# Optimization experiments

Measured on AMD Instinct MI355X. Metric: run time of the kernel, lower is better.

Reference implementation:

```python
"""Hybrid conditioned decoder trunk: DEPTH layers, each with a parallel head-group token mixer
(differential attention | Conformer convolution module | short gated convolution | multi-scale causal pooling)
sharing ONE combined input projection and ONE output projection, then a squared-ReLU MLP.
Every sub-layer is pre-RMSNorm + adaLN shift/scale/gate from a per-sequence conditioning vector c.

Inputs:  x (BATCH, SEQ, D_MODEL) float32, c (BATCH, D_MODEL) float32, per-layer weights stacked on a leading DEPTH axis.
Output:  (BATCH, SEQ, D_MODEL).
"""
import math
import jax, jax.numpy as jnp
from jax import lax
import numpy as np

D_MODEL = 1024
BATCH = 8
SEQ = 2048
DEPTH = 4

MIX_WIDTH = D_MODEL
GROUP_WIDTH = MIX_WIDTH // 4
ATTN_HEADS = 4
ATTN_QK_DIM = GROUP_WIDTH // ATTN_HEADS // 2
ATTN_V_DIM = 2 * ATTN_QK_DIM
Q_BLOCK = 128
CONF_KERNEL = 31
SHORT_KERNEL = 3
POOL_WINDOWS = (2, 4, 8, 16)
POOL_GROUPS = len(POOL_WINDOWS)
POOL_GROUP_DIM = GROUP_WIDTH // POOL_GROUPS
D_FF = 4 * D_MODEL
EPS = 1e-6
N_MOD = 6

A_QK = ATTN_HEADS * 2 * ATTN_QK_DIM
A_V = ATTN_HEADS * ATTN_V_DIM
B_IN = 2 * GROUP_WIDTH
C_IN = 3 * GROUP_WIDTH
D_IN = GROUP_WIDTH
IN_WIDTH = 2 * A_QK + A_V + B_IN + C_IN + D_IN
IN_SPLITS = (A_QK, 2 * A_QK, 2 * A_QK + A_V, 2 * A_QK + A_V + B_IN, 2 * A_QK + A_V + B_IN + C_IN)


def rms_norm(x, g):
    xf = x.astype(jnp.float32)
    y = xf * lax.rsqrt(jnp.mean(xf * xf, axis=-1, keepdims=True) + EPS)
    return (y * g.astype(jnp.float32)).astype(x.dtype)


def layer_norm(x, g, b):
    xf = x.astype(jnp.float32)
    mu = jnp.mean(xf, axis=-1, keepdims=True)
    var = jnp.mean(jnp.square(xf - mu), axis=-1, keepdims=True)
    y = (xf - mu) * lax.rsqrt(var + EPS)
    return (y * g.astype(jnp.float32) + b.astype(jnp.float32)).astype(x.dtype)


def causal_dwconv(x, w):
    k = w.shape[0]
    ch = x.shape[-1]
    return lax.conv_general_dilated(
        x, w[:, None, :].astype(x.dtype), window_strides=(1,), padding=[(k - 1, 0)],
        dimension_numbers=('NWC', 'WIO', 'NWC'), feature_group_count=ch)


def diff_attention(q, k, v, lam_p, q_g, k_g, sub_g, lam_init):
    b, s, _ = q.shape
    q = rms_norm(q.reshape(b, s, ATTN_HEADS, 2, ATTN_QK_DIM), q_g).transpose(0, 2, 3, 1, 4)
    k = rms_norm(k.reshape(b, s, ATTN_HEADS, 2, ATTN_QK_DIM), k_g).transpose(0, 2, 3, 1, 4)
    v = v.reshape(b, s, ATTN_HEADS, ATTN_V_DIM).transpose(0, 2, 1, 3)
    lp = lam_p.astype(jnp.float32)
    lam = jnp.exp(jnp.sum(lp[0] * lp[1])) - jnp.exp(jnp.sum(lp[2] * lp[3])) + lam_init
    scale = ATTN_QK_DIM ** -0.5
    nb = s // Q_BLOCK
    qb = jnp.moveaxis(q.reshape(b, ATTN_HEADS, 2, nb, Q_BLOCK, ATTN_QK_DIM), 3, 0)
    starts = jnp.arange(nb) * Q_BLOCK
    kpos = jnp.arange(s)

    def block(args):
        qi, st = args
        sc = jnp.einsum('bhmqd,bhmkd->bhmqk', qi, k).astype(jnp.float32) * scale
        mask = kpos[None, :] <= (st + jnp.arange(Q_BLOCK))[:, None]
        p = jax.nn.softmax(jnp.where(mask, sc, -jnp.inf), axis=-1)
        a = p[:, :, 0] - lam * p[:, :, 1]
        return jnp.einsum('bhqk,bhkd->bhqd', a.astype(v.dtype), v)

    out = lax.map(block, (qb, starts))
    out = jnp.moveaxis(out, 0, 2).reshape(b, ATTN_HEADS, s, ATTN_V_DIM)
    out = rms_norm(out, sub_g) * (1.0 - lam_init)
    return out.transpose(0, 2, 1, 3).reshape(b, s, ATTN_HEADS * ATTN_V_DIM)


def conformer_conv(u, dw_w, dw_b, ln_g, ln_b):
    val, gate = jnp.split(u, 2, axis=-1)
    h = val * jax.nn.sigmoid(gate)
    h = causal_dwconv(h, dw_w) + dw_b
    return jax.nn.silu(layer_norm(h, ln_g, ln_b))


def short_gated_conv(u, w):
    bg, cg, xc = jnp.split(u, 3, axis=-1)
    return bg * causal_dwconv(cg * xc, w)


def multiscale_pool(u, w_pool, scale):
    b, s, _ = u.shape
    xf = u.reshape(b, s, POOL_GROUPS, POOL_GROUP_DIM).astype(jnp.float32)
    cs = jnp.concatenate([jnp.zeros((b, 1, POOL_GROUPS, POOL_GROUP_DIM), jnp.float32),
                          jnp.cumsum(xf, axis=1)], axis=1)
    t = np.arange(s)
    pooled = []
    for g, w in enumerate(POOL_WINDOWS):
        lo = np.maximum(t + 1 - w, 0)
        cnt = jnp.asarray(np.minimum(t + 1, w).astype(np.float32))
        pooled.append((cs[:, 1:, g] - cs[:, lo, g]) / cnt[None, :, None])
    y = (jnp.stack(pooled, axis=2) - xf).astype(u.dtype)
    y = jnp.einsum('bsgc,gcd->bsgd', y, w_pool)
    return y.reshape(b, s, GROUP_WIDTH) * scale


def setup_inputs(seed: int = 0) -> dict:
    key = jax.random.key(seed)
    ks = jax.random.split(key, 24)
    f32 = jnp.float32
    nrm = lambda k, shape, sd: jax.random.normal(k, shape, f32) * sd
    L = DEPTH
    return {
        'x': nrm(ks[0], (BATCH, SEQ, D_MODEL), 1.0),
        'c': nrm(ks[1], (BATCH, D_MODEL), 1.0),
        'w_ada': nrm(ks[2], (L, D_MODEL, N_MOD * D_MODEL), D_MODEL ** -0.5),
        'b_ada': nrm(ks[3], (L, N_MOD * D_MODEL), 0.02),
        'norm1_g': 1.0 + nrm(ks[4], (L, D_MODEL), 0.02),
        'norm2_g': 1.0 + nrm(ks[5], (L, D_MODEL), 0.02),
        'w_in': nrm(ks[6], (L, D_MODEL, IN_WIDTH), D_MODEL ** -0.5),
        'w_out': nrm(ks[7], (L, MIX_WIDTH, D_MODEL), MIX_WIDTH ** -0.5),
        'q_norm_g': 1.0 + nrm(ks[8], (L, ATTN_QK_DIM), 0.02),
        'k_norm_g': 1.0 + nrm(ks[9], (L, ATTN_QK_DIM), 0.02),
        'lam_params': nrm(ks[10], (L, 4, ATTN_QK_DIM), 0.1),
        'attn_sub_g': 1.0 + nrm(ks[11], (L, ATTN_V_DIM), 0.02),
        'conf_dw_w': nrm(ks[12], (L, CONF_KERNEL, GROUP_WIDTH), CONF_KERNEL ** -0.5),
        'conf_dw_b': nrm(ks[13], (L, GROUP_WIDTH), 0.02),
        'conf_ln_g': 1.0 + nrm(ks[14], (L, GROUP_WIDTH), 0.02),
        'conf_ln_b': nrm(ks[15], (L, GROUP_WIDTH), 0.02),
        'short_conv_w': nrm(ks[16], (L, SHORT_KERNEL, GROUP_WIDTH), SHORT_KERNEL ** -0.5),
        'pool_w': nrm(ks[17], (L, POOL_GROUPS, POOL_GROUP_DIM, POOL_GROUP_DIM), POOL_GROUP_DIM ** -0.5),
        'pool_scale': 1.0 + nrm(ks[18], (L, GROUP_WIDTH), 0.1),
        'w_ff1': nrm(ks[19], (L, D_MODEL, D_FF), D_MODEL ** -0.5),
        'w_ff2': nrm(ks[20], (L, D_FF, D_MODEL), D_FF ** -0.5),
    }


def reference(x, c, w_ada, b_ada, norm1_g, norm2_g, w_in, w_out, q_norm_g, k_norm_g, lam_params,
              attn_sub_g, conf_dw_w, conf_dw_b, conf_ln_g, conf_ln_b, short_conv_w, pool_w, pool_scale,
              w_ff1, w_ff2):
    c_act = jax.nn.silu(c)
    for l in range(DEPTH):
        lam_init = 0.8 - 0.6 * math.exp(-0.3 * l)
        mod = (c_act @ w_ada[l] + b_ada[l])[:, None, :]
        sh1, sc1, g1, sh2, sc2, g2 = jnp.split(mod, N_MOD, axis=-1)
        h = rms_norm(x, norm1_g[l]) * (1.0 + sc1) + sh1
        proj = h @ w_in[l]
        qa, ka, va, ub, uc, ud = jnp.split(proj, IN_SPLITS, axis=-1)
        ya = diff_attention(qa, ka, va, lam_params[l], q_norm_g[l], k_norm_g[l], attn_sub_g[l], lam_init)
        yb = conformer_conv(ub, conf_dw_w[l], conf_dw_b[l], conf_ln_g[l], conf_ln_b[l])
        yc = short_gated_conv(uc, short_conv_w[l])
        yd = multiscale_pool(ud, pool_w[l], pool_scale[l])
        mix = jnp.concatenate([ya, yb, yc, yd], axis=-1) @ w_out[l]
        x = x + g1 * mix
        h = rms_norm(x, norm2_g[l]) * (1.0 + sc2) + sh2
        x = x + g2 * (jnp.square(jax.nn.relu(h @ w_ff1[l])) @ w_ff2[l])
    return x
```

## Files before the change

### kernel.hip

```cpp
#include <hip/hip_runtime.h>
#include <cstdio>
#include <cstdint>
#include <cmath>
namespace pg8 {
#define PG8_LAS __attribute__((address_space(3)))
typedef unsigned short bf16_t;
typedef short bf16x8 __attribute__((ext_vector_type(8)));
typedef float f32x4 __attribute__((ext_vector_type(4)));
typedef unsigned u32x4 __attribute__((ext_vector_type(4)));
constexpr int BM = 256, BK = 64, HALF = 128, HTB = HALF * BK * 2  , STAGE_BYTES = 8 * HTB, NXCD = 8, WGM = 8;

__host__ __device__ __forceinline__ int lds_byte(int r, int c) { const int st = (r >> 4) * 2 + (c >> 5), rr = r & 15, cc = c & 31, ob = rr * 64 + cc * 2; return st * 1024 + (ob ^ (((ob >> 9) & 1) << 5)); }
__host__ __device__ __forceinline__ void stage_rc(int b, int& R, int& C) { const int st = b / 1024, sb = b % 1024, swz = sb ^ (((sb >> 9) & 1) << 5); R = (st >> 1) * 16 + swz / 64; C = (st & 1) * 32 + (swz % 64) / 2; }
__host__ __device__ __forceinline__ int perm32(int rho) { const int n = rho >> 4, i = rho & 15; return 8 * (i >> 2) + 4 * n + (i & 3); }

struct Unit { int pm, pn; };
struct Gemm { const bf16_t* A; const bf16_t* Bt; int M, N, K; };

struct StaticOrder {
    int nM, nN, nwg, G, c;
    __host__ __device__ void init(int M, int N, int G_, int c_) { nM = M / BM; nN = N / BM; nwg = nM * nN; G = G_; c = c_; }
    __host__ __device__ bool next(int i, Unit& u) const {
        const long L = (long)i * G + c; if (L >= nwg) return false;
        int wgid = (int)L; { const int q = nwg / NXCD, r = nwg % NXCD, xcd = wgid % NXCD, off = wgid / NXCD; wgid = (xcd < r ? xcd * (q + 1) : r * (q + 1) + (xcd - r) * q) + off; }
// ... 233 lines not shown
#ifndef PREP_UPFRONT
#define PREP_UPFRONT 1
#endif

constexpr size_t MiB = 1u << 20;
constexpr size_t WS_CTL = 0, CTL_ZERO_BYTES = 1 * MiB;
constexpr size_t WS_MOD = 1 * MiB;
constexpr size_t WS_BIAS1 = 2 * MiB;
constexpr size_t WS_BIAS2 = 3 * MiB;
constexpr size_t WS_SSQ1 = 4 * MiB, WS_SSQ2 = 5 * MiB;
constexpr size_t WS_WT = 8 * MiB;
constexpr size_t WT_IN = 0, WT_OUT = (size_t)NIN * DM * 2, WT_FF1 = WT_OUT + (size_t)DM * DM * 2, WT_FF2 = WT_FF1 + (size_t)FF * DM * 2, WT_LAYER = WT_FF2 + (size_t)FF * DM * 2;
constexpr size_t WS_HA = WS_WT + DEPTH * WT_LAYER;
constexpr size_t WS_XB = WS_HA + (size_t)M * DM * 2;
constexpr size_t WS_PROJ = WS_XB + (size_t)M * DM * 2;
constexpr size_t WS_MIX = WS_PROJ + (size_t)M * NIN * 2;
constexpr size_t WS_HID = WS_PROJ;
constexpr size_t WS_END = WS_HID + (size_t)M * FF * 2;
static_assert(WT_LAYER == (size_t)(NIN + DM + FF + FF) * DM * 2 && WS_HA % 256 == 0 && WS_PROJ % 256 == 0 && WS_MIX % 256 == 0 && WS_HID % 256 == 0 && WS_MIX + (size_t)M * DM * 2 <= WS_END, "ws map");
constexpr int CW_BAR = 4096;

constexpr int RING_OFF = 0, RING_BYTES = 131072;
constexpr int LDSCTL_OFF = RING_BYTES, MISC_OFF = LDSCTL_OFF + 320;
constexpr int RT_OFF = LDSCTL_OFF + 512;
constexpr int LDS_BYTES = 147456;
static_assert(RT_OFF + 8 * 256 * 4 <= LDS_BYTES, "LDS map");

#define GAS __attribute__((address_space(1)))
#define LAS __attribute__((address_space(3)))
typedef unsigned short bf16;
typedef unsigned v4u __attribute__((ext_vector_type(4)));
typedef unsigned v2u __attribute__((ext_vector_type(2)));
typedef float f32x4 __attribute__((ext_vector_type(4)));
typedef float f32x2 __attribute__((ext_vector_type(2)));
typedef short bf16x8 __attribute__((ext_vector_type(8)));
typedef short s16x4 __attribute__((ext_vector_type(4)));
typedef GAS unsigned gu32;
#define RLX_AGENT __ATOMIC_RELAXED, __HIP_MEMORY_SCOPE_AGENT
#define LDS_WAIT() asm volatile("s_waitcnt lgkmcnt(0)" ::: "memory")
#define VM_WAIT() asm volatile("s_waitcnt vmcnt(0)" ::: "memory")
__device__ __forceinline__ unsigned f2bf(float f) { unsigned u = __builtin_bit_cast(unsigned, f); return (u + 0x7fffu + ((u >> 16) & 1u)) >> 16; }
__device__ __forceinline__ unsigned pk2(float lo, float hi) { return f2bf(lo) | (f2bf(hi) << 16); }
__device__ __forceinline__ float bflo(unsigned v) { return __builtin_bit_cast(float, v << 16); }
__device__ __forceinline__ float bfhi(unsigned v) { return __builtin_bit_cast(float, v & 0xffff0000u); }
__device__ __forceinline__ float wave_sum(float v) {
#pragma unroll
    for (int o = 1; o < 64; o <<= 1) v += __shfl_xor(v, o);
    return v;
}
__device__ __forceinline__ float wave_max(float v) {
#pragma unroll
    for (int o = 1; o < 64; o <<= 1) v = fmaxf(v, __shfl_xor(v, o));
    return v;
}
__device__ __forceinline__ float sigmoidf_(float v) { return 1.0f / (1.0f + __expf(-v)); }

#define XB_TMO      128
#define XB_XCNT(j)  (256  + 64 * (j))
#define XB_XSUB(j)  (1280 + 64 * (j))
#define XB_XGEN(j)  (2304 + 64 * (j))
#define XB_TOP      3328
#define XB_TOPGEN   3392
#define XCD_BAR_WORDS 3456
#define XB_SPIN_CAP (1u << 18)

__device__ __forceinline__ unsigned xb_ld(unsigned* p)              { return __hip_atomic_load(p, __ATOMIC_RELAXED, __HIP_MEMORY_SCOPE_AGENT); }
__device__ __forceinline__ unsigned xb_add(unsigned* p, unsigned v) { return __hip_atomic_fetch_add(p, v, __ATOMIC_RELAXED, __HIP_MEMORY_SCOPE_AGENT); }
__device__ __forceinline__ unsigned xb_xcc_id() { return (unsigned)__builtin_amdgcn_s_getreg((3 << 11) | 20) & 0xFu; }
#define XB_SPIN(cond, bar) do { unsigned _sp = 0; while (cond) { __builtin_amdgcn_s_sleep(1); \
    if ((++_sp & 255u) == 0u) { if (xb_ld(&(bar)[XB_TMO])) break; if (_sp > XB_SPIN_CAP) { atomicAdd(&(bar)[XB_TMO], 1u); break; } } } } while (0)

struct XcdBarrier { unsigned* bar; unsigned x; volatile LAS unsigned* st; };

__device__ __forceinline__ XcdBarrier xcd_barrier_post(unsigned* bar, volatile LAS unsigned* st) {
    XcdBarrier b; b.bar = bar; b.x = xb_xcc_id(); b.st = st;
    if (threadIdx.x == 0) (void)xb_add(&bar[XB_XCNT(b.x)], 1u);
    return b;
}
__device__ __forceinline__ void xcd_barrier_complete(unsigned* bar, unsigned x, unsigned& nloc, unsigned& nx) {
    const unsigned G = gridDim.x * gridDim.y * gridDim.z;
    unsigned sum, cnt, mine, sp = 0u;
    for (;;) {
        sum = 0u; cnt = 0u; mine = 0u;
#pragma unroll
        for (unsigned j = 0; j < 16; ++j) { const unsigned c = xb_ld(&bar[XB_XCNT(j)]); sum += c; cnt += (c > 0u) ? 1u : 0u; mine = (j == x) ? c : mine; }
        if (sum == G) break;
        __builtin_amdgcn_s_sleep(1);
        if ((++sp & 255u) == 0u) { if (xb_ld(&bar[XB_TMO])) break; if (sp > XB_SPIN_CAP) { atomicAdd(&bar[XB_TMO], 1u); break; } }
    }
    nloc = mine > 0u ? mine : 1u; nx = cnt > 0u ? cnt : 1u;
}
__device__ __forceinline__ void xcd_barrier(const XcdBarrier& b) {
    asm volatile("s_waitcnt vmcnt(0)" ::: "memory");
    __syncthreads();
    if (threadIdx.x == 0) {
        unsigned* bar = b.bar;
        __builtin_amdgcn_s_waitcnt(0);
        unsigned nloc = b.st[0], nx = b.st[1];
        if (nloc == 0u) { xcd_barrier_complete(bar, b.x, nloc, nx); b.st[0] = nloc; b.st[1] = nx; }
        const unsigned old = xb_add(&bar[XB_XSUB(b.x)], 1u);
        const unsigned gen = old / nloc;
        if (old + 1u == (gen + 1u) * nloc) {
            __builtin_amdgcn_fence(__ATOMIC_RELEASE, "agent");
            asm volatile("s_waitcnt vmcnt(0)" ::: "memory");
            const unsigned og = xb_add(&bar[XB_TOP], 1u);
            const unsigned tg = og / nx;
            if (og + 1u == (tg + 1u) * nx) xb_add(&bar[XB_TOPGEN], 1u);
            else XB_SPIN(xb_ld(&bar[XB_TOPGEN]) == tg, bar);
            __builtin_amdgcn_fence(__ATOMIC_ACQUIRE, "agent");
            xb_add(&bar[XB_XGEN(b.x)], 1u);
            asm volatile("s_waitcnt vmcnt(0)" ::: "memory");
        } else {
            XB_SPIN(xb_ld(&bar[XB_XGEN(b.x)]) == gen, bar);
            __builtin_amdgcn_fence(__ATOMIC_ACQUIRE, "agent");
            asm volatile("s_waitcnt vmcnt(0)" ::: "memory");
        }
    }
    __syncthreads();
}

struct Frame {
    LAS unsigned char* lds;
    volatile LAS unsigned* MISC;
    gu32* ctl;
    int tid, lane, wave;
    int vcu, G;
    const float *x, *c, *w_ada, *b_ada, *n1g, *n2g, *w_in, *w_out, *qng, *kng, *lamp, *subg, *cdw, *cdb, *clg, *clb, *scw, *poolw, *poolsc, *w_ff1, *w_ff2;
    float* out;
    unsigned char* ws;
    float *MOD, *BIAS1, *BIAS2, *SSQ1, *SSQ2;
    bf16 *HA, *XB, *PROJ, *MIX, *HID;
};
__device__ __forceinline__ bf16* wt_ptr(const Frame& F, int l, size_t off) { return (bf16*)(F.ws + WS_WT + (size_t)l * WT_LAYER + off); }

__device__ __forceinline__ void mod_item(Frame& F, int l, int strip) {
    const int j0 = strip * 32, tid = F.tid;
    LAS float* cact = (LAS float*)(F.lds);
    LAS float* red = (LAS float*)(F.lds + 32768);
    for (int i = tid; i < 8192; i += NWAVES * 64) { const int b = i >> 10, k = i & 1023; const float v = F.c[b * 1024 + k]; cact[k * 8 + b] = v * sigmoidf_(v); }
    __syncthreads();
    {
        const int col4 = tid & 7, kp = tid >> 3;
        const float* wp = F.w_ada + ((size_t)l * 1024 + kp * 16) * NMOD + j0 + col4 * 4;
        f32x4 w[16];
#pragma unroll
        for (int k = 0; k < 16; ++k) w[k] = *(const f32x4*)(wp + (size_t)k * NMOD);
        f32x4 acc[8];
#pragma unroll
        for (int b = 0; b < 8; ++b) acc[b] = (f32x4){0.f, 0.f, 0.f, 0.f};
#pragma unroll
        for (int k = 0; k < 16; ++k) {
            const LAS f32x4* ca = (const LAS f32x4*)(cact + (kp * 16 + k) * 8);
            const f32x4 c0 = ca[0], c1 = ca[1];
            acc[0] += w[k] * c0[0]; acc[1] += w[k] * c0[1]; acc[2] += w[k] * c0[2]; acc[3] += w[k] * c0[3];
            acc[4] += w[k] * c1[0]; acc[5] += w[k] * c1[1]; acc[6] += w[k] * c1[2]; acc[7] += w[k] * c1[3];
        }
#pragma unroll
        for (int b = 0; b < 8; ++b) *(LAS f32x4*)(red + (kp * 8 + b) * 32 + col4 * 4) = acc[b];
    }
    __syncthreads();
    if (tid < 256) { const int b = tid >> 5, cc = tid & 31; float s = F.b_ada[l * NMOD + j0 + cc];
#pragma unroll 16
        for (int kp = 0; kp < 64; ++kp) s += red[(kp * 8 + b) * 32 + cc];
        F.MOD[((size_t)l * 8 + b) * NMOD + j0 + cc] = s; }
    __syncthreads();
}
constexpr int TS = 260;
__device__ __forceinline__ void transpose_item(Frame& F, const float* W, int K, int N, bf16* WT, int kb, int nb, const float* Wp, const float* psc, int mode = 0) {
    const int k0 = 64 * kb, n0 = 256 * nb, lane = F.lane, wv = F.wave;
    LAS float* tile = (LAS float*)(F.lds);
    {
        f32x4 v[8];
#pragma unroll
        for (int i = 0; i < 8; ++i) v[i] = *(const f32x4*)(W + (size_t)(k0 + 8 * wv + i) * N + n0 + 4 * lane);
#pragma unroll
        for (int i = 0; i < 8; ++i) { if (psc) v[i] = v[i] * psc[8 * wv + i]; if (mode < 3) *(LAS f32x4*)(tile + (8 * wv + i) * TS + 4 * lane) = v[i]; else asm volatile("" :: "v"(v[i])); }
    }
    LDS_WAIT(); __syncthreads();
    if (mode >= 2) return;
    if (Wp) {
        typedef float f32x4_t __attribute__((ext_vector_type(4)));
        const int li = lane & 15, lk = lane >> 4;
        f32x4_t acc[4][2];
#pragma unroll
        for (int ct = 0; ct < 4; ++ct) { acc[ct][0] = (f32x4_t){0.f, 0.f, 0.f, 0.f}; acc[ct][1] = acc[ct][0]; }
#pragma unroll 4
        for (int d0 = 0; d0 < 64; d0 += 4) {
            const float b0 = tile[(d0 + lk) * TS + 32 * wv + li], b1 = tile[(d0 + lk) * TS + 32 * wv + 16 + li];
#pragma unroll
            for (int ct = 0; ct < 4; ++ct) { const float a = Wp[(16 * ct + li) * 64 + d0 + lk];
                acc[ct][0] = __builtin_amdgcn_mfma_f32_16x16x4f32(a, b0, acc[ct][0], 0, 0, 0); acc[ct][1] = __builtin_amdgcn_mfma_f32_16x16x4f32(a, b1, acc[ct][1], 0, 0, 0); }
        }
        LDS_WAIT(); __syncthreads();
#pragma unroll
        for (int ct = 0; ct < 4; ++ct)
#pragma unroll
            for (int r = 0; r < 4; ++r) { tile[(16 * ct + 4 * lk + r) * TS + 32 * wv + li] = acc[ct][0][r]; tile[(16 * ct + 4 * lk + r) * TS + 32 * wv + 16 + li] = acc[ct][1][r]; }
        LDS_WAIT(); __syncthreads();
    }
    {
        const int n = 32 * wv + (lane & 31), ch = lane >> 5;
#pragma unroll
        for (int j = 0; j < 4; ++j) { const int c = 4 * ch + j; const LAS float* s = tile + (8 * c) * TS + n;
            v4u o; o.x = pk2(s[0 * TS], s[1 * TS]); o.y = pk2(s[2 * TS], s[3 * TS]); o.z = pk2(s[4 * TS], s[5 * TS]); o.w = pk2(s[6 * TS], s[7 * TS]);
            if (mode == 0) *(GAS v4u*)(WT + (size_t)(n0 + n) * K + k0 + 8 * c) = o; else asm volatile("" :: "v"(o)); }
    }
    LDS_WAIT(); __syncthreads();
}
__device__ __forceinline__ void prep_layer(Frame& F, int L, int rank, int nranks, int what = 3) {
    constexpr int I_MOD = NMOD / 32, I_IN = (DM / 64) * (NIN / 256), I_OUT = (DM / 64) * (DM / 256), I_1 = (DM / 64) * (FF / 256), I_2 = (FF / 64) * (DM / 256), I_ALL = I_MOD + I_IN + I_OUT + I_1 + I_2;
    const int l = L;
#pragma unroll 1
    for (int it = rank; it < I_ALL; it += nranks) {
        int r = it;
        if (r < I_MOD) { if (what & 1) mod_item(F, l, r); continue; } r -= I_MOD;
        if (!(what & 2)) continue;
        if (r < I_IN) { transpose_item(F, F.w_in + (size_t)l * DM * NIN, DM, NIN, wt_ptr(F, l, WT_IN), r / (NIN / 256), r % (NIN / 256), nullptr, nullptr, what >> 2); continue; } r -= I_IN;
        if (r < I_OUT) { const int kb = r / 4, nb = r % 4;
            if (kb < 12) transpose_item(F, F.w_out + (size_t)l * DM * DM, DM, DM, wt_ptr(F, l, WT_OUT), kb, nb, nullptr, nullptr, what >> 2);
            else transpose_item(F, F.w_out + (size_t)l * DM * DM, DM, DM, wt_ptr(F, l, WT_OUT), kb, nb, F.poolw + ((size_t)l * 4 + (kb - 12)) * 4096, F.poolsc + l * 256 + 64 * (kb - 12), what >> 2);
            continue; } r -= I_OUT;
        if (r < I_1) { transpose_item(F, F.w_ff1 + (size_t)l * DM * FF, DM, FF, wt_ptr(F, l, WT_FF1), r / (FF / 256), r % (FF / 256), nullptr, nullptr, what >> 2); continue; } r -= I_1;
        transpose_item(F, F.w_ff2 + (size_t)l * FF * DM, FF, DM, wt_ptr(F, l, WT_FF2), r / 4, r % 4, nullptr, nullptr, what >> 2);
    }
}
__device__ __forceinline__ void bias_layer(Frame& F, int l) {
    const int gw = F.vcu * NWAVES + F.wave, NGW = F.G * NWAVES, lane = F.lane;
#pragma unroll 1
    for (int kind = 0; kind < 2; ++kind) {
        const int N = kind ? FF : NIN;
        const bf16* Wt = wt_ptr(F, l, kind ? WT_FF1 : WT_IN);
        const float* sh = F.MOD + (size_t)l * 8 * NMOD + (kind ? 3072 : 0);
        float* outp = kind ? F.BIAS2 + (size_t)l * 8 * FF : F.BIAS1 + (size_t)l * 8 * NIN;
        f32x4 shr[8][4];
#pragma unroll
        for (int b = 0; b < 8; ++b)
#pragma unroll
            for (int j = 0; j < 4; ++j) shr[b][j] = *(const f32x4*)(sh + (size_t)b * NMOD + 16 * lane + 4 * j);
        for (int n = gw; n < N; n += NGW) {
            const v4u w0 = *(const v4u*)(Wt + (size_t)n * DM + 16 * lane), w1 = *(const v4u*)(Wt + (size_t)n * DM + 16 * lane + 8);
            const f32x4 wv0 = (f32x4){bflo(w0.x), bfhi(w0.x), bflo(w0.y), bfhi(w0.y)}, wv1 = (f32x4){bflo(w0.z), bfhi(w0.z), bflo(w0.w), bfhi(w0.w)};
            const f32x4 wv2 = (f32x4){bflo(w1.x), bfhi(w1.x), bflo(w1.y), bfhi(w1.y)}, wv3 = (f32x4){bflo(w1.z), bfhi(w1.z), bflo(w1.w), bfhi(w1.w)};
            float a[8];
#pragma unroll
            for (int b = 0; b < 8; ++b) { const f32x4 t = shr[b][0] * wv0 + shr[b][1] * wv1 + shr[b][2] * wv2 + shr[b][3] * wv3; a[b] = wave_sum((t[0] + t[1]) + (t[2] + t[3])); }
            if (lane == 0) {
#pragma unroll
                for (int b = 0; b < 8; ++b) outp[(size_t)b * N + n] = a[b]; }
        }
    }
}
__device__ __forceinline__ void p0b(Frame& F) {
#pragma unroll 1
    for (int L = 0; L < (PREP_UPFRONT ? DEPTH : 1); ++L) bias_layer(F, L);
    const int gw = F.vcu * NWAVES + F.wave, NGW = F.G * NWAVES, lane = F.lane;
    for (int m = gw; m < M; m += NGW) {
        const int b = m >> 11; const GAS f32x4* xr = (const GAS f32x4*)(F.x + (size_t)m * DM) + lane;
        const f32x4* gr = (const f32x4*)(F.n1g) + lane; const f32x4* sr = (const f32x4*)(F.MOD + (size_t)b * NMOD + 1024) + lane;
        float ss = 0.f; GAS v2u* o8 = (GAS v2u*)(F.HA + (size_t)m * DM) + lane;
#pragma unroll
        for (int j = 0; j < 4; ++j) { const f32x4 v = xr[64 * j]; ss += (v[0] * v[0] + v[1] * v[1]) + (v[2] * v[2] + v[3] * v[3]);
            const f32x4 h = v * gr[64 * j] * (sr[64 * j] + 1.0f); v2u w; w.x = pk2(h[0], h[1]); w.y = pk2(h[2], h[3]); o8[64 * j] = w; }
        ss = wave_sum(ss);
        if (lane < 16) F.SSQ1[(size_t)lane * M + m] = lane == 0 ? ss : 0.f;
    }
}
__device__ __forceinline__ void rstd_table(Frame& F, const pg8::StaticOrder& S, const float* ssq) {
    LAS float* tab = (LAS float*)(F.lds + RT_OFF);
    pg8::Unit u;
    for (int ui = 0; ui < 8 && S.next(ui, u); ++ui) {
        if (F.tid < 256) { const int row = u.pm * 256 + F.tid; float s = 0.f;
#pragma unroll
            for (int p = 0; p < 16; ++p) s += ssq[(size_t)p * M + row];
            tab[ui * 256 + F.tid] = __builtin_amdgcn_rsqf(s * (1.0f / DM) + EPS); }
    }
    LDS_WAIT(); __syncthreads();
}

__device__ __forceinline__ s16x4 vtr(const LAS unsigned char* p) { typedef short v4i16_t __attribute__((ext_vector_type(4))); return __builtin_bit_cast(s16x4, __builtin_amdgcn_ds_read_tr16_b64_v4i16((LAS v4i16_t*)p)); }
__device__ __forceinline__ void glds16(const void* gsrc, LAS unsigned char* dst) { __builtin_amdgcn_global_load_lds((const unsigned*)gsrc, (LAS unsigned*)dst, 16, 0, 0); }
__device__ __forceinline__ void attn_qk(f32x4 (&s)[2][4], const LAS unsigned char* kb_, bf16x8 q0, bf16x8 q1, f32x4 negM) {
#pragma unroll
    for (int kb = 0; kb < 4; ++kb) { const bf16x8 k0 = *(const LAS bf16x8*)(kb_ + kb * 256), k1 = *(const LAS bf16x8*)(kb_ + 4096 + kb * 256);
        s[0][kb] = __builtin_amdgcn_mfma_f32_16x16x32_bf16(k0, q0, negM, 0, 0, 0); s[1][kb] = __builtin_amdgcn_mfma_f32_16x16x32_bf16(k1, q1, negM, 0, 0, 0); }
}
__device__ __forceinline__ void attn_pv(f32x4 (&s)[2][4], f32x4 (&o)[2][4], f32x4 (&ol)[2], const LAS unsigned char* vb_, int vE, int vO, bool band, int key0, int qrow) {
    if (band) {
#pragma unroll
        for (int kb = 0; kb < 4; ++kb)
#pragma unroll
            for (int r = 0; r < 4; ++r) { const int key = key0 + 16 * kb + r; if (key > qrow) { s[0][kb][r] = -INFINITY; s[1][kb][r] = -INFINITY; } }
    }
#pragma unroll
    for (int kb = 0; kb < 4; ++kb)
#pragma unroll
        for (int r = 0; r < 4; ++r) { s[0][kb][r] = __builtin_amdgcn_exp2f(s[0][kb][r]); s[1][kb][r] = __builtin_amdgcn_exp2f(s[1][kb][r]); }
    bf16x8 pw[2][2];
#pragma unroll
    for (int m = 0; m < 2; ++m)
#pragma unroll
        for (int ks = 0; ks < 2; ++ks) { v4u w; w.x = pg8::cvt_pk_bf16(s[m][2 * ks][0], s[m][2 * ks][1]); w.y = pg8::cvt_pk_bf16(s[m][2 * ks][2], s[m][2 * ks][3]);
            w.z = pg8::cvt_pk_bf16(s[m][2 * ks + 1][0], s[m][2 * ks + 1][1]); w.w = pg8::cvt_pk_bf16(s[m][2 * ks + 1][2], s[m][2 * ks + 1][3]); pw[m][ks] = __builtin_bit_cast(bf16x8, w); }
    const bf16x8 ones = (bf16x8){0x3F80, 0x3F80, 0x3F80, 0x3F80, 0x3F80, 0x3F80, 0x3F80, 0x3F80};
#pragma unroll
    for (int ks = 0; ks < 2; ++ks) {
#pragma unroll
        for (int d0 = 0; d0 < 4; ++d0) { const LAS unsigned char* vp = vb_ + ((d0 & 1) ? vO : vE) + (d0 >> 1) * 4096 + (2 * ks) * 1024;
            const s16x4 lo = vtr(vp), hi = vtr(vp + 1024);
            const bf16x8 vf = (bf16x8){lo[0], lo[1], lo[2], lo[3], hi[0], hi[1], hi[2], hi[3]};
            o[0][d0] = __builtin_amdgcn_mfma_f32_16x16x32_bf16(pw[0][ks], vf, o[0][d0], 0, 0, 0);
            o[1][d0] = __builtin_amdgcn_mfma_f32_16x16x32_bf16(pw[1][ks], vf, o[1][d0], 0, 0, 0); }
        ol[0] = __builtin_amdgcn_mfma_f32_16x16x32_bf16(pw[0][ks], ones, ol[0], 0, 0, 0);
        ol[1] = __builtin_amdgcn_mfma_f32_16x16x32_bf16(pw[1][ks], ones, ol[1], 0, 0, 0); }
}
__device__ __forceinline__ void attn_epilogue(Frame& F, const f32x4 (&o)[2][4], const f32x4 (&ol)[2], const float (&sgv)[4], float lam, bf16* op) {
    const int lane = F.lane;
#pragma unroll
    for (int r = 0; r < 4; ++r) {
        const float a0 = 1.0f / ol[0][r], a1 = lam / ol[1][r];
        float ov[4], ss = 0.f;
#pragma unroll
        for (int d0 = 0; d0 < 4; ++d0) { ov[d0] = o[0][d0][r] * a0 - o[1][d0][r] * a1; ss += ov[d0] * ov[d0]; }
        ss += __shfl_xor(ss, 1); ss += __shfl_xor(ss, 2); ss += __shfl_xor(ss, 4); ss += __shfl_xor(ss, 8);
        const float rn = __builtin_amdgcn_rsqf(ss * (1.0f / 64.0f) + EPS);
#pragma unroll
        for (int d0 = 0; d0 < 4; ++d0) op[(size_t)r * DM + 16 * d0] = (bf16)f2bf(ov[d0] * rn * sgv[d0]);
    }
    (void)lane;
}
__device__ __forceinline__ void attn_pair(Frame& F, int l, int b, int h, int sidx, float lam, float negMv, float outscale) {
    const int lane = F.lane, wid = F.wave, fr = lane & 15, fq = lane >> 4;
    LAS unsigned char* lds = F.lds;
    const size_t rowbase = (size_t)b * SEQ;
    const bf16* proj = F.PROJ;
    const int qbA = 15 - sidx, qbB = sidx, NTa = 2 * (qbA + 1), NTb = 2 * (qbB + 1), S = NTa + NTb;
    const bf16* qpA = proj + (rowbase + qbA * 128 + 16 * wid + fr) * NIN + h * 64 + 8 * fq;
    const bf16* qpB = proj + (rowbase + qbB * 128 + 16 * wid + fr) * NIN + h * 64 + 8 * fq;
    const bf16x8 qa0 = *(const bf16x8*)qpA, qa1 = *(const bf16x8*)(qpA + 32), qb0 = *(const bf16x8*)qpB, qb1 = *(const bf16x8*)(qpB + 32);
    const bf16* ksrc = proj + (rowbase + lane) * NIN + 256 + h * 64 + wid * 8;
    const bf16* vsrc = proj + (rowbase + 16 * (wid & 3) + (lane >> 2)) * NIN + 512 + h * 64 + (wid >> 2) * 32 + 8 * ((lane & 3) ^ (2 * ((lane >> 4) & 1)));
    LAS unsigned char* kdst = lds + wid * 1024;
    LAS unsigned char* vdst = lds + 16384 + wid * 1024;
    f32x4 o[2][4], ol[2];
#pragma unroll
    for (int m = 0; m < 2; ++m) { ol[m] = (f32x4){0.f, 0.f, 0.f, 0.f};
#pragma unroll
        for (int d = 0; d < 4; ++d) o[m][d] = (f32x4){0.f, 0.f, 0.f, 0.f}; }
    const f32x4 negM = (f32x4){negMv, negMv, negMv, negMv};
    const int koff = fq * 1024 + fr * 16;
    const int prow = fr >> 2, pp = fr & 3;
    const int vrow = (4 * fq + prow) * 64 + (pp & 1) * 8 + (pp >> 1) * 16;
    const int vE = vrow + 32 * (fq & 1), vO = vrow + 32 * (1 - (fq & 1));
    float sgv[4];
#pragma unroll
    for (int d0 = 0; d0 < 4; ++d0) sgv[d0] = F.subg[l * 64 + 16 * d0 + fr] * outscale;
#define ATT_TILE(s) ((s) < NTa ? (s) : (s) - NTa)
    glds16(ksrc + (size_t)ATT_TILE(0) * 64 * NIN, kdst); glds16(vsrc + (size_t)ATT_TILE(0) * 64 * NIN, vdst); glds16(ksrc + (size_t)ATT_TILE(1) * 64 * NIN, kdst + 8192);
    VM_WAIT(); __syncthreads();
    f32x4 sA[2][4], sB[2][4];
    attn_qk(sA, lds + koff, qa0, qa1, negM);
#define ATT_STEP(s, CUR, NXT) do { \
        VM_WAIT(); __syncthreads(); \
        if ((s) + 2 < S) glds16(ksrc + (size_t)ATT_TILE((s) + 2) * 64 * NIN, kdst + ((s) & 1) * 8192); \
        if ((s) + 1 < S) glds16(vsrc + (size_t)ATT_TILE((s) + 1) * 64 * NIN, vdst + (((s) + 1) & 1) * 8192); \
        if ((s) + 1 < S) { const bool nb_ = ((s) + 1 >= NTa); attn_qk(NXT, lds + (((s) + 1) & 1) * 8192 + koff, nb_ ? qb0 : qa0, nb_ ? qb1 : qa1, negM); } \
        { const bool inB_ = (s) >= NTa; const int tile_ = ATT_TILE(s), NTu_ = inB_ ? NTb : NTa, q0_ = (inB_ ? qbB : qbA) * 128; \
          attn_pv(CUR, o, ol, lds + 16384 + ((s) & 1) * 8192, vE, vO, tile_ >= NTu_ - 2, 64 * tile_ + 4 * fq, q0_ + 16 * wid + fr); \
          if (tile_ == NTu_ - 1) { attn_epilogue(F, o, ol, sgv, lam, F.MIX + (rowbase + q0_ + 16 * wid + 4 * fq) * DM + h * 64 + fr); \
              _Pragma("unroll") for (int m_ = 0; m_ < 2; ++m_) { ol[m_] = (f32x4){0.f, 0.f, 0.f, 0.f}; _Pragma("unroll") for (int d_ = 0; d_ < 4; ++d_) o[m_][d_] = (f32x4){0.f, 0.f, 0.f, 0.f}; } } } \
    } while (0)
#pragma unroll 1
    for (int s = 0; s < S; s += 2) { ATT_STEP(s, sA, sB); ATT_STEP(s + 1, sB, sA); }
#undef ATT_STEP
#undef ATT_TILE
    __syncthreads();
}
__device__ __forceinline__ void attn_phase(Frame& F, int l) {
    const int lane = F.lane; const float* lp = F.lamp + l * 128;
    float pa = lane < 32 ? lp[lane] * lp[32 + lane] : 0.f, pb = lane < 32 ? lp[64 + lane] * lp[96 + lane] : 0.f;
    pa = wave_sum(pa); pb = wave_sum(pb);
    const float lam_init = 0.8f - 0.6f * __expf(-0.3f * (float)l);
    const float lam = __expf(pa) - __expf(pb) + lam_init;
    const float gq = wave_max(fabsf(F.qng[l * 32 + (lane & 31)])), gk = wave_max(fabsf(F.kng[l * 32 + (lane & 31)]));
    const float negMv = -(QSCALE * 32.0f * gq * gk);
    for (int pi = F.vcu; pi < 256; pi += F.G) {
        const int bh = pi >> 3, s = pi & 7;
        attn_pair(F, l, bh >> 2, bh & 3, s, lam, negMv, 1.0f - lam_init);
    }
}
__device__ __forceinline__ unsigned bld(__amdgpu_buffer_rsrc_t r, int voff, int soff) { return __builtin_amdgcn_raw_buffer_load_b32(r, voff, soff, 0); }
__device__ __forceinline__ f32x2 bld2(__amdgpu_buffer_rsrc_t r, int voff, int soff) { typedef unsigned u2 __attribute__((ext_vector_type(2))); const u2 v = __builtin_amdgcn_raw_buffer_load_b64(r, voff, soff, 0); return __builtin_bit_cast(f32x2, v); }
__device__ __forceinline__ void mixer_tile(Frame& F, int l, int tt) {
    const int tid = F.tid, lane = F.lane; const int b = tt >> 5, s0 = (tt & 31) * 64; const int rowbase = b * SEQ;
    LAS float* cbuf = (LAS float*)F.lds;
    const int c2 = (tid & 127) * 2, tq = F.wave >> 1, sb = s0 + 16 * tq;
    const __amdgpu_buffer_rsrc_t rp = __builtin_amdgcn_make_buffer_rsrc((void*)F.PROJ, 0, (int)((size_t)M * NIN * 2), 0x00020000);
    const __amdgpu_buffer_rsrc_t rm = __builtin_amdgcn_make_buffer_rsrc((void*)F.MIX, 0, (int)((size_t)M * DM * 2), 0x00020000);
    const int vo = c2 * 2;
    {
        unsigned cgr[18], xcr[18], bgr[16], udr[31];
#pragma unroll
        for (int j = 0; j < 18; ++j) { const int s = sb - 2 + j, sc = s < 0 ? 0 : s; const int so = (rowbase + sc) * (NIN * 2) + 1536 * 2; cgr[j] = bld(rp, vo, so); xcr[j] = bld(rp, vo, so + 512); }
#pragma unroll
        for (int j = 0; j < 16; ++j) bgr[j] = bld(rp, vo, (rowbase + sb + j) * (NIN * 2) + 1280 * 2);
#pragma unroll
        for (int j = 0; j < 31; ++j) { const int s = sb - 15 + j, sc = s < 0 ? 0 : s; udr[j] = bld(rp, vo, (rowbase + sc) * (NIN * 2) + 2048 * 2); }
        const __amdgpu_buffer_rsrc_t rw = __builtin_amdgcn_make_buffer_rsrc((void*)(F.scw + (size_t)l * 3 * 256), 0, 3 * 256 * 4, 0x00020000);
        f32x2 w3[3];
#pragma unroll
        for (int k = 0; k < 3; ++k) w3[k] = bld2(rw, c2 * 4, k * 1024);
        f32x2 pr[18];
#pragma unroll
        for (int j = 0; j < 18; ++j) { const float ok = (sb - 2 + j) >= 0 ? 1.f : 0.f; pr[j] = (f32x2){bflo(cgr[j]) * bflo(xcr[j]) * ok, bfhi(cgr[j]) * bfhi(xcr[j]) * ok}; }
#pragma unroll
        for (int i = 0; i < 16; ++i) { const f32x2 cv = w3[0] * pr[i] + w3[1] * pr[i + 1] + w3[2] * pr[i + 2];
            __builtin_amdgcn_raw_buffer_store_b32(pk2(bflo(bgr[i]) * cv[0], bfhi(bgr[i]) * cv[1]), rm, vo, (rowbase + sb + i) * (DM * 2) + 512 * 2, 0); }
        const int win = 2 << (c2 >> 6);
#pragma unroll
        for (int i = 0; i < 16; ++i) { f32x2 sum = (f32x2){0.f, 0.f};
#pragma unroll
            for (int k = 1; k < 16; ++k) { const float ok = (k < win && sb + i - k >= 0) ? 1.f : 0.f; sum += (f32x2){bflo(udr[15 + i - k]), bfhi(udr[15 + i - k])} * ok; }
            const int s = sb + i; const float rc = 1.0f / (float)((s + 1 < win) ? (s + 1) : win); const f32x2 ut = (f32x2){bflo(udr[15 + i]), bfhi(udr[15 + i])}; const f32x2 y = (sum + ut) * rc - ut;
            __builtin_amdgcn_raw_buffer_store_b32(pk2(y[0], y[1]), rm, vo, (rowbase + s) * (DM * 2) + 768 * 2, 0); }
    }
    {
        unsigned rv[46], rg[46];
#pragma unroll
        for (int j = 0; j < 46; ++j) { const int s = sb - 30 + j, sc = s < 0 ? 0 : s; const int so = (rowbase + sc) * (NIN * 2) + 768 * 2; rv[j] = bld(rp, vo, so); rg[j] = bld(rp, vo, so + 512); }
        const __amdgpu_buffer_rsrc_t rw = __builtin_amdgcn_make_buffer_rsrc((void*)(F.cdw + (size_t)l * 31 * 256), 0, 31 * 256 * 4, 0x00020000);
        f32x2 w[31];
#pragma unroll
        for (int k = 0; k < 31; ++k) w[k] = bld2(rw, c2 * 4, k * 1024);
        f32x2 acc[16];
        const f32x2 bias = *(const f32x2*)(F.cdb + l * 256 + c2);
#pragma unroll
        for (int i = 0; i < 16; ++i) acc[i] = bias;
#pragma unroll
        for (int j = 0; j < 46; ++j) { const float ok = (sb - 30 + j) >= 0 ? 1.f : 0.f;
            const f32x2 hv = (f32x2){bflo(rv[j]) * sigmoidf_(bflo(rg[j])) * ok, bfhi(rv[j]) * sigmoidf_(bfhi(rg[j])) * ok};
#pragma unroll
            for (int i = 0; i < 16; ++i) { if (j - i >= 0 && j - i <= 30) acc[i] += w[j - i] * hv; } }
#pragma unroll
        for (int i = 0; i < 16; ++i) *(LAS f32x2*)(cbuf + (16 * tq + i) * 256 + c2) = acc[i];
    }
    LDS_WAIT(); __syncthreads();
    {
        const f32x4 g = *(const f32x4*)(F.clg + l * 256 + 4 * lane), bb = *(const f32x4*)(F.clb + l * 256 + 4 * lane);
#pragma unroll 2
        for (int i = 0; i < 8; ++i) { const int t = 8 * F.wave + i; const f32x4 v = *(const LAS f32x4*)(cbuf + t * 256 + 4 * lane);
            const float mu = wave_sum((v[0] + v[1]) + (v[2] + v[3])) * (1.0f / 256.0f); const f32x4 d = v - mu;
            const float var = wave_sum((d[0] * d[0] + d[1] * d[1]) + (d[2] * d[2] + d[3] * d[3])) * (1.0f / 256.0f);
            const float rs = __builtin_amdgcn_rsqf(var + EPS); f32x4 y = d * rs * g + bb;
            y[0] *= sigmoidf_(y[0]); y[1] *= sigmoidf_(y[1]); y[2] *= sigmoidf_(y[2]); y[3] *= sigmoidf_(y[3]);
            v2u w; w.x = pk2(y[0], y[1]); w.y = pk2(y[2], y[3]);
            *(v2u*)(F.MIX + ((size_t)rowbase + s0 + t) * DM + 256 + 4 * lane) = w; }
    }
    __syncthreads();
}

struct Args { const float* in[21]; float* out; unsigned char* ws; int ph_lo, ph_hi, li, pad; };
__global__ void __launch_bounds__(NWAVES * 64, 2) trunk_fwd(Args args) {
    extern __shared__ __attribute__((aligned(16))) unsigned char lds[];
    Frame F;
    F.lds = (LAS unsigned char*)lds;
    F.MISC = (volatile LAS unsigned*)(F.lds + MISC_OFF);
    F.tid = threadIdx.x; F.lane = F.tid & 63; F.wave = __builtin_amdgcn_readfirstlane(F.tid >> 6);
    F.G = gridDim.x; { const int bx = blockIdx.x; F.vcu = (F.G % 8 == 0) ? (bx % 8) * (F.G / 8) + bx / 8 : bx; }
    unsigned char* ws = args.ws; F.ws = ws;
    F.ctl = (gu32*)(ws + WS_CTL);
    F.x = args.in[0]; F.c = args.in[1]; F.w_ada = args.in[2]; F.b_ada = args.in[3]; F.n1g = args.in[4]; F.n2g = args.in[5]; F.w_in = args.in[6]; F.w_out = args.in[7];
    F.qng = args.in[8]; F.kng = args.in[9]; F.lamp = args.in[10]; F.subg = args.in[11]; F.cdw = args.in[12]; F.cdb = args.in[13]; F.clg = args.in[14]; F.clb = args.in[15];
    F.scw = args.in[16]; F.poolw = args.in[17]; F.poolsc = args.in[18]; F.w_ff1 = args.in[19]; F.w_ff2 = args.in[20]; F.out = args.out;
    F.MOD = (float*)(ws + WS_MOD); F.BIAS1 = (float*)(ws + WS_BIAS1); F.BIAS2 = (float*)(ws + WS_BIAS2); F.SSQ1 = (float*)(ws + WS_SSQ1); F.SSQ2 = (float*)(ws + WS_SSQ2);
    F.HA = (bf16*)(ws + WS_HA); F.XB = (bf16*)(ws + WS_XB); F.PROJ = (bf16*)(ws + WS_PROJ); F.MIX = (bf16*)(ws + WS_MIX); F.HID = (bf16*)(ws + WS_HID);
    for (int u = F.tid; u < (LDS_BYTES - LDSCTL_OFF) / 4; u += NWAVES * 64) ((LAS unsigned*)(F.lds + LDSCTL_OFF))[u] = 0u;
    __syncthreads();
    XcdBarrier bar; bar.bar = (unsigned*)(F.ctl + CW_BAR); bar.x = 0; bar.st = nullptr;
    if (!MK_PER_PHASE) bar = xcd_barrier_post((unsigned*)(F.ctl + CW_BAR), F.MISC + 8);
    const int lo = args.ph_lo, hi = args.ph_hi;
#define IN(k) (lo <= (k) && (k) < hi)
#define SEAM(k) do { if (IN((k) + 1)) xcd_barrier(bar); } while (0)

#ifndef PROBE_DUP
#define PROBE_DUP 0
#endif
#ifndef PROBE_N
#define PROBE_N 2
#endif
#define REPS(k) (((PROBE_DUP >> (k)) & 1) ? PROBE_N : 1)
    if (IN(0)) { for (int rep = 0; rep < REPS(0); ++rep) { if (rep) xcd_barrier(bar);
#pragma unroll 1
        for (int L = 0; L < (PREP_UPFRONT ? DEPTH : 1); ++L) prep_layer(F, L, F.vcu, F.G, rep ? ((PROBE_DUP >> 8) & 15) : 3); } SEAM(0); }
    if (IN(1)) { for (int rep = 0; rep < REPS(1); ++rep) { if (rep) xcd_barrier(bar); p0b(F); } SEAM(1); }
#pragma unroll 1
    for (int l = 0; l < DEPTH; ++l) {
        const int p = 2 + 5 * l;
        { int tl = threadIdx.x; asm volatile("" : "+v"(tl)); F.tid = tl; F.lane = tl & 63; F.wave = __builtin_amdgcn_readfirstlane(tl >> 6); }
        int bxl = blockIdx.x; asm volatile("" : "+s"(bxl));
        const float* modl = F.MOD + (size_t)l * 8 * NMOD;
        if (IN(p)) {
            for (int rep = 0; rep < REPS(2); ++rep) { if (rep) { xcd_barrier(bar); int tl = threadIdx.x; asm volatile("" : "+v"(tl)); F.tid = tl; F.lane = tl & 63; F.wave = __builtin_amdgcn_readfirstlane(tl >> 6); asm volatile("" : "+s"(bxl)); }
            pg8::Gemm g{F.HA, wt_ptr(F, l, WT_IN), M, NIN, DM}; pg8::StaticOrder S; S.init(M, NIN, F.G, bxl);
            rstd_table(F, S, F.SSQ1);
            pg8::EpiProj E{F.PROJ, F.BIAS1 + (size_t)l * 8 * NIN, (const LAS float*)(F.lds + RT_OFF), F.qng + l * 32, F.kng + l * 32, QSCALE};
            pg8::gemm_phase<pg8::EpiProj, pg8::StaticOrder, true, true>(F.lds + RING_OFF, g, S, E, F.tid);
            if (!PREP_UPFRONT && l + 1 < DEPTH && !rep) {
                const int nun = (M / 256) * (NIN / 256), rounds = (nun + F.G - 1) / F.G, first_idle = nun - (rounds - 1) * F.G;
                if (first_idle >= F.G) prep_layer(F, l + 1, F.vcu, F.G); else if (bxl >= first_idle) prep_layer(F, l + 1, bxl - first_idle, F.G - first_idle); } }
            SEAM(p);
        }
        if (IN(p + 1)) {
            for (int rep = 0; rep < REPS(3); ++rep) { if (rep) xcd_barrier(bar); attn_phase(F, l); }
            for (int rep = 0; rep < REPS(4); ++rep) { if (rep) xcd_barrier(bar); for (int tt = F.vcu; tt < 256; tt += F.G) mixer_tile(F, l, tt); }
            if (!PREP_UPFRONT && l + 1 < DEPTH) bias_layer(F, l + 1);
            SEAM(p + 1);
        }
        if (IN(p + 2)) {
            for (int rep = 0; rep < REPS(5); ++rep) { if (rep) { xcd_barrier(bar); int tl = threadIdx.x; asm volatile("" : "+v"(tl)); F.tid = tl; F.lane = tl & 63; F.wave = __builtin_amdgcn_readfirstlane(tl >> 6); asm volatile("" : "+s"(bxl)); }
            pg8::Gemm g{F.MIX, wt_ptr(F, l, WT_OUT), M, DM, DM}; pg8::StaticOrder S; S.init(M, DM, F.G, bxl);
            pg8::EpiRes E{(l == 0 || rep) ? F.x : nullptr, F.XB, nullptr, rep ? F.PROJ : F.XB, modl + 2048, modl + 4096, F.n2g + l * DM, rep ? (bf16*)((unsigned char*)F.PROJ + 32 * MiB) : F.HA, rep ? (float*)((unsigned char*)F.PROJ + 64 * MiB) : F.SSQ2, 1};
            pg8::gemm_phase<pg8::EpiRes, pg8::StaticOrder, true, true>(F.lds + RING_OFF, g, S, E, F.tid); }
            SEAM(p + 2);
        }
        if (IN(p + 3)) {
            for (int rep = 0; rep < REPS(6); ++rep) { if (rep) { xcd_barrier(bar); int tl = threadIdx.x; asm volatile("" : "+v"(tl)); F.tid = tl; F.lane = tl & 63; F.wave = __builtin_amdgcn_readfirstlane(tl >> 6); asm volatile("" : "+s"(bxl)); }
            pg8::Gemm g{F.HA, wt_ptr(F, l, WT_FF1), M, FF, DM}; pg8::StaticOrder S; S.init(M, FF, F.G, bxl);
            rstd_table(F, S, F.SSQ2);
            pg8::EpiFF1 E{F.HID, F.BIAS2 + (size_t)l * 8 * FF, (const LAS float*)(F.lds + RT_OFF)};
            pg8::gemm_phase<pg8::EpiFF1, pg8::StaticOrder, true, true>(F.lds + RING_OFF, g, S, E, F.tid); }
            SEAM(p + 3);
        }
        if (IN(p + 4)) {
            for (int rep = 0; rep < REPS(7); ++rep) { if (rep) { xcd_barrier(bar); int tl = threadIdx.x; asm volatile("" : "+v"(tl)); F.tid = tl; F.lane = tl & 63; F.wave = __builtin_amdgcn_readfirstlane(tl >> 6); asm volatile("" : "+s"(bxl)); }
            pg8::Gemm g{F.HID, wt_ptr(F, l, WT_FF2), M, DM, FF}; pg8::StaticOrder S; S.init(M, DM, F.G, bxl);
            const int nl = l + 1 < DEPTH ? l + 1 : l;
            if (rep && l + 1 == DEPTH) break;
            pg8::EpiRes E{rep ? F.x : nullptr, F.XB, (l + 1 == DEPTH && !rep) ? F.out : nullptr, rep ? (bf16*)F.out : F.XB, modl + 5120, F.MOD + (size_t)nl * 8 * NMOD + 1024, F.n1g + nl * DM, rep ? (bf16*)((unsigned char*)F.out + 32 * MiB) : F.HA, rep ? (float*)(F.ws + WS_SSQ2) : F.SSQ1, (l + 1 < DEPTH || rep) ? 1 : 0};
            pg8::gemm_phase<pg8::EpiRes, pg8::StaticOrder, true, true>(F.lds + RING_OFF, g, S, E, F.tid); }
            if (l + 1 < DEPTH) SEAM(p + 4);
        }
    }
#undef IN
#undef SEAM
}

extern "C" void kernel_launch(void* const* d_in, const int* in_sizes, int n_in, void* d_out, int out_size, void* d_ws, size_t ws_size, hipStream_t stream) {
    static int grid = 0;
    if (grid == 0) {
        if (n_in != 21 || in_sizes[0] != M * DM || out_size != M * DM || ws_size < WS_END) { fprintf(stderr, "kernel_launch: unexpected problem shape (n_in %d, in0 %d, out %d, ws %zu, need %zu); nothing launched\n", n_in, n_in > 0 ? in_sizes[0] : -1, out_size, ws_size, (size_t)WS_END); grid = -1; return; }
        int dev = 0, cus = 0, per_cu = 0;
        if (hipGetDevice(&dev) != hipSuccess || hipDeviceGetAttribute(&cus, hipDeviceAttributeMultiprocessorCount, dev) != hipSuccess) { fprintf(stderr, "kernel_launch: device query failed\n"); grid = -1; return; }
        if (hipFuncSetAttribute((const void*)trunk_fwd, hipFuncAttributeMaxDynamicSharedMemorySize, LDS_BYTES) != hipSuccess) { fprintf(stderr, "kernel_launch: hipFuncSetAttribute failed\n"); grid = -1; return; }
        if (hipOccupancyMaxActiveBlocksPerMultiprocessor(&per_cu, (const void*)trunk_fwd, NWAVES * 64, LDS_BYTES) != hipSuccess || per_cu < 1) { fprintf(stderr, "kernel_launch: occupancy query reports %d workgroups per CU\n", per_cu); }
        (void)hipGetLastError();
        grid = cus;
    }
    if (grid < 0) return;
    if (hipMemsetAsync((char*)d_ws + WS_CTL, 0, CTL_ZERO_BYTES, stream) != hipSuccess) { fprintf(stderr, "kernel_launch: hipMemsetAsync failed\n"); return; }
    Args a{};
    for (int i = 0; i < 21; ++i) a.in[i] = (const float*)d_in[i];
    a.out = (float*)d_out; a.ws = (unsigned char*)d_ws;
#if MK_PER_PHASE
    for (int li = 0; li < N_PHASES; ++li) { a.ph_lo = li; a.ph_hi = li + 1; a.li = li;
        hipLaunchKernelGGL(trunk_fwd, dim3(grid), dim3(NWAVES * 64), LDS_BYTES, stream, a); }
#else
    a.ph_lo = 0; a.ph_hi = N_PHASES; a.li = 0;
    hipLaunchKernelGGL(trunk_fwd, dim3(grid), dim3(NWAVES * 64), LDS_BYTES, stream, a);
#endif
    const hipError_t le = hipPeekAtLastError();
    if (le != hipSuccess) fprintf(stderr, "kernel_launch: launch failed: %s\n", hipGetErrorName(le));
}
```

Before: 2.166 ms.

## Deepen attention K/V LDS pipeline to four stages with partial vmcnt waits

```diff
diff --git a/kernel.hip b/kernel.hip
--- a/kernel.hip
+++ b/kernel.hip
@@ -559,12 +559,21 @@
         for (int ks = 0; ks < 2; ++ks) { v4u w; w.x = pg8::cvt_pk_bf16(s[m][2 * ks][0], s[m][2 * ks][1]); w.y = pg8::cvt_pk_bf16(s[m][2 * ks][2], s[m][2 * ks][3]);
             w.z = pg8::cvt_pk_bf16(s[m][2 * ks + 1][0], s[m][2 * ks + 1][1]); w.w = pg8::cvt_pk_bf16(s[m][2 * ks + 1][2], s[m][2 * ks + 1][3]); pw[m][ks] = __builtin_bit_cast(bf16x8, w); }
     const bf16x8 ones = (bf16x8){0x3F80, 0x3F80, 0x3F80, 0x3F80, 0x3F80, 0x3F80, 0x3F80, 0x3F80};
+    const unsigned va0 = (unsigned)(size_t)(vb_ + vE), va1 = (unsigned)(size_t)(vb_ + vO);
 #pragma unroll
     for (int ks = 0; ks < 2; ++ks) {
-#pragma unroll
-        for (int d0 = 0; d0 < 4; ++d0) { const LAS unsigned char* vp = vb_ + ((d0 & 1) ? vO : vE) + (d0 >> 1) * 4096 + (2 * ks) * 1024;
-            const s16x4 lo = vtr(vp), hi = vtr(vp + 1024);
-            const bf16x8 vf = (bf16x8){lo[0], lo[1], lo[2], lo[3], hi[0], hi[1], hi[2], hi[3]};
+        s16x4 lo[4], hi[4];
+#define ATT_TR(dst, addr, off) asm volatile("ds_read_b64_tr_b16 %0, %1 offset:%c2" : "=&v"(dst) : "v"(addr), "i"(off) : "memory")
+        if (ks == 0) { ATT_TR(lo[0], va0, 0); ATT_TR(hi[0], va0, 1024); ATT_TR(lo[1], va1, 0); ATT_TR(hi[1], va1, 1024);
+                       ATT_TR(lo[2], va0, 4096); ATT_TR(hi[2], va0, 4096 + 1024); ATT_TR(lo[3], va1, 4096); ATT_TR(hi[3], va1, 4096 + 1024); }
+        else         { ATT_TR(lo[0], va0, 2048); ATT_TR(hi[0], va0, 2048 + 1024); ATT_TR(lo[1], va1, 2048); ATT_TR(hi[1], va1, 2048 + 1024);
+                       ATT_TR(lo[2], va0, 4096 + 2048); ATT_TR(hi[2], va0, 4096 + 2048 + 1024); ATT_TR(lo[3], va1, 4096 + 2048); ATT_TR(hi[3], va1, 4096 + 2048 + 1024); }
+#undef ATT_TR
+        asm volatile("s_waitcnt lgkmcnt(0)" : "+v"(lo[0]), "+v"(hi[0]), "+v"(lo[1]), "+v"(hi[1]), "+v"(lo[2]), "+v"(hi[2]), "+v"(lo[3]), "+v"(hi[3]) :: "memory");
+        __builtin_amdgcn_sched_barrier(0);
+#pragma unroll
+        for (int d0 = 0; d0 < 4; ++d0) {
+            const bf16x8 vf = (bf16x8){lo[d0][0], lo[d0][1], lo[d0][2], lo[d0][3], hi[d0][0], hi[d0][1], hi[d0][2], hi[d0][3]};
             o[0][d0] = __builtin_amdgcn_mfma_f32_16x16x32_bf16(pw[0][ks], vf, o[0][d0], 0, 0, 0);
             o[1][d0] = __builtin_amdgcn_mfma_f32_16x16x32_bf16(pw[1][ks], vf, o[1][d0], 0, 0, 0); }
         ol[0] = __builtin_amdgcn_mfma_f32_16x16x32_bf16(pw[0][ks], ones, ol[0], 0, 0, 0);
@@ -597,7 +606,7 @@
     const bf16* ksrc = proj + (rowbase + lane) * NIN + 256 + h * 64 + wid * 8;
     const bf16* vsrc = proj + (rowbase + 16 * (wid & 3) + (lane >> 2)) * NIN + 512 + h * 64 + (wid >> 2) * 32 + 8 * ((lane & 3) ^ (2 * ((lane >> 4) & 1)));
     LAS unsigned char* kdst = lds + wid * 1024;
-    LAS unsigned char* vdst = lds + 16384 + wid * 1024;
+    LAS unsigned char* vdst = lds + 32768 + wid * 1024;
     f32x4 o[2][4], ol[2];
 #pragma unroll
     for (int m = 0; m < 2; ++m) { ol[m] = (f32x4){0.f, 0.f, 0.f, 0.f};
@@ -612,25 +621,32 @@
 #pragma unroll
     for (int d0 = 0; d0 < 4; ++d0) sgv[d0] = F.subg[l * 64 + 16 * d0 + fr] * outscale;
 #define ATT_TILE(s) ((s) < NTa ? (s) : (s) - NTa)
-    glds16(ksrc + (size_t)ATT_TILE(0) * 64 * NIN, kdst); glds16(vsrc + (size_t)ATT_TILE(0) * 64 * NIN, vdst); glds16(ksrc + (size_t)ATT_TILE(1) * 64 * NIN, kdst + 8192);
-    VM_WAIT(); __syncthreads();
+#define ATT_SRC(s) ((size_t)ATT_TILE((s) < S ? (s) : S - 1) * 64 * NIN)
+#define ATT_BAR(N) do { asm volatile("s_waitcnt vmcnt(" #N ") lgkmcnt(0)" ::: "memory"); __builtin_amdgcn_s_barrier(); asm volatile("" ::: "memory"); } while (0)
+    glds16(ksrc + ATT_SRC(0), kdst);
+    glds16(ksrc + ATT_SRC(1), kdst + 8192); glds16(vsrc + ATT_SRC(0), vdst);
+    glds16(ksrc + ATT_SRC(2), kdst + 2 * 8192); glds16(vsrc + ATT_SRC(1), vdst + 8192);
+    glds16(ksrc + ATT_SRC(3), kdst + 3 * 8192); glds16(vsrc + ATT_SRC(2), vdst + 2 * 8192);
+    ATT_BAR(6);
     f32x4 sA[2][4], sB[2][4];
     attn_qk(sA, lds + koff, qa0, qa1, negM);
 #define ATT_STEP(s, CUR, NXT) do { \
-        VM_WAIT(); __syncthreads(); \
-        if ((s) + 2 < S) glds16(ksrc + (size_t)ATT_TILE((s) + 2) * 64 * NIN, kdst + ((s) & 1) * 8192); \
-        if ((s) + 1 < S) glds16(vsrc + (size_t)ATT_TILE((s) + 1) * 64 * NIN, vdst + (((s) + 1) & 1) * 8192); \
-        if ((s) + 1 < S) { const bool nb_ = ((s) + 1 >= NTa); attn_qk(NXT, lds + (((s) + 1) & 1) * 8192 + koff, nb_ ? qb0 : qa0, nb_ ? qb1 : qa1, negM); } \
+        ATT_BAR(4); \
+        glds16(ksrc + ATT_SRC((s) + 4), kdst + ((s) & 3) * 8192); glds16(vsrc + ATT_SRC((s) + 3), vdst + (((s) + 3) & 3) * 8192); \
+        if ((s) + 1 < S) { const bool nb_ = ((s) + 1 >= NTa); attn_qk(NXT, lds + (((s) + 1) & 3) * 8192 + koff, nb_ ? qb0 : qa0, nb_ ? qb1 : qa1, negM); } \
         { const bool inB_ = (s) >= NTa; const int tile_ = ATT_TILE(s), NTu_ = inB_ ? NTb : NTa, q0_ = (inB_ ? qbB : qbA) * 128; \
-          attn_pv(CUR, o, ol, lds + 16384 + ((s) & 1) * 8192, vE, vO, tile_ >= NTu_ - 2, 64 * tile_ + 4 * fq, q0_ + 16 * wid + fr); \
+          attn_pv(CUR, o, ol, lds + 32768 + ((s) & 3) * 8192, vE, vO, tile_ >= NTu_ - 2, 64 * tile_ + 4 * fq, q0_ + 16 * wid + fr); \
           if (tile_ == NTu_ - 1) { attn_epilogue(F, o, ol, sgv, lam, F.MIX + (rowbase + q0_ + 16 * wid + 4 * fq) * DM + h * 64 + fr); \
+              asm volatile("s_waitcnt vmcnt(0)" ::: "memory");      \
               _Pragma("unroll") for (int m_ = 0; m_ < 2; ++m_) { ol[m_] = (f32x4){0.f, 0.f, 0.f, 0.f}; _Pragma("unroll") for (int d_ = 0; d_ < 4; ++d_) o[m_][d_] = (f32x4){0.f, 0.f, 0.f, 0.f}; } } } \
     } while (0)
 #pragma unroll 1
     for (int s = 0; s < S; s += 2) { ATT_STEP(s, sA, sB); ATT_STEP(s + 1, sB, sA); }
 #undef ATT_STEP
 #undef ATT_TILE
-    __syncthreads();
+#undef ATT_SRC
+    ATT_BAR(0);
+#undef ATT_BAR
 }
 __device__ __forceinline__ void attn_phase(Frame& F, int l) {
     const int lane = F.lane; const float* lp = F.lamp + l * 128;
```

New measurement: 2.154 ms. About the same (-0.6%).
